# Kernel optimization log

Measured on AMD Instinct MI355X. Metric: run time of the kernel, lower is better.

The kernel has to match this reference:

```python
"""Hybrid bidirectional encoder trunk, two layers, applied to two request groups with shared weights.

Layer i uses token mixer (i mod 2): 0 = windowed grouped-query attention (+-128 tokens, ALiBi, per-head sink logit),
1 = 2-D neighbourhood attention over a GRID_W-wide token grid with a learned 2-D relative position bias.
In every layer 4 memory cross-attention heads run in parallel with the mixer heads (one combined input
projection, one output projection). Each layer is followed by a gated ConvFFN. Pre-RMSNorm, plain residuals,
final RMSNorm.

Inputs : x_prompt (BATCH, SEQ, D_MODEL), x_sample (DEC_BATCH, DEC_SEQ, D_MODEL),
         mem_prompt (BATCH, MEM_LEN, D_MODEL), mem_sample (DEC_BATCH, MEM_LEN, D_MODEL), weights.
Outputs: (y_prompt (BATCH, SEQ, D_MODEL), y_sample (DEC_BATCH, DEC_SEQ, D_MODEL)).
"""
import jax, jax.numpy as jnp
from jax import lax
import numpy as np

D_MODEL = 1024
BATCH = 32
SEQ = 2048
DEPTH = 2
DEC_BATCH = 1
DEC_SEQ = 16384

HEAD_DIM = 64
N_Q_HEADS = 12
N_KV_HEADS_A = 4
N_MEM_HEADS = 4
MEM_LEN = 256
WINDOW = 128
BLOCK = 128
GRID_W = 64
NA_ROWS_MAX = 8
NA_COLS = 16
D_FF = 2816
CONV_W = 3
EPS = 1e-6
NEG = -1e30
N_LAYERS_A = (DEPTH + 1) // 2
N_LAYERS_B = DEPTH // 2
Q_WIDTH = N_Q_HEADS * HEAD_DIM
KV_WIDTH_A = N_KV_HEADS_A * HEAD_DIM
MEM_WIDTH = N_MEM_HEADS * HEAD_DIM
IN_WIDTH_A = Q_WIDTH + 2 * KV_WIDTH_A + MEM_WIDTH
IN_WIDTH_B = 3 * Q_WIDTH + MEM_WIDTH
MIX_WIDTH = Q_WIDTH + MEM_WIDTH
RPB_ROWS = 2 * NA_ROWS_MAX - 1
RPB_COLS = 2 * NA_COLS - 1


def rms_norm(x, g):
    xf = x.astype(jnp.float32)
    y = xf * lax.rsqrt(jnp.mean(xf * xf, axis=-1, keepdims=True) + EPS)
    return (y * g.astype(jnp.float32)).astype(x.dtype)


def alibi_slopes(n):
    return jnp.asarray((2.0 ** (-8.0 * np.arange(1, n + 1, dtype=np.float32) / n)).astype(np.float32))


def window_gqa(q, k, v, sink):
    """q (B,T,Hq,d), k/v (B,T,Hkv,d), sink (Hq,) -> (B,T,Hq*d). Each query sees |t-s| <= WINDOW."""
    B, T, Hq, d = q.shape
    Hkv = k.shape[2]
    rep = Hq // Hkv
    nb = T // BLOCK
    kb_len = BLOCK + 2 * WINDOW
    kp = jnp.pad(k, ((0, 0), (WINDOW, WINDOW), (0, 0), (0, 0)))
    vp = jnp.pad(v, ((0, 0), (WINDOW, WINDOW), (0, 0), (0, 0)))
    qg = q.reshape(B, T, Hkv, rep, d)
    rel = jnp.arange(BLOCK)[:, None] - jnp.arange(kb_len)[None, :] + WINDOW
    in_window = jnp.abs(rel) <= WINDOW
    alibi = -alibi_slopes(Hq).reshape(Hkv, rep, 1, 1) * jnp.abs(rel).astype(jnp.float32)
    sink_f = sink.astype(jnp.float32).reshape(Hkv, rep, 1)
    scale = HEAD_DIM ** -0.5

    def one_block(j):
        start = j * BLOCK
        qb = lax.dynamic_slice_in_dim(qg, start, BLOCK, axis=1).astype(jnp.float32)
        kb = lax.dynamic_slice_in_dim(kp, start, kb_len, axis=1).astype(jnp.float32)
        vb = lax.dynamic_slice_in_dim(vp, start, kb_len, axis=1).astype(jnp.float32)
        s_pos = start - WINDOW + jnp.arange(kb_len)
        valid = in_window & ((s_pos >= 0) & (s_pos < T))[None, :]
        sc = jnp.einsum('bqgrd,bkgd->bgrqk', qb, kb) * scale + alibi
        sc = jnp.where(valid, sc, NEG)
        m = jnp.maximum(sc.max(axis=-1), sink_f)
        p = jnp.exp(sc - m[..., None])
        denom = p.sum(axis=-1) + jnp.exp(sink_f - m)
        o = jnp.einsum('bgrqk,bkgd->bqgrd', p, vb)
        o = o / jnp.transpose(denom, (0, 3, 1, 2))[..., None]
        return o.astype(q.dtype)

    out = lax.map(one_block, jnp.arange(nb))
    return jnp.moveaxis(out, 0, 1).reshape(B, T, Hq * d)


def neighbourhood_attn(q, k, v, rpb):
    """q/k/v (B,T,H,d), rpb (H,RPB_ROWS,RPB_COLS) -> (B,T,H*d). Token t sits at (t//GRID_W, t%GRID_W)."""
    B, T, H, d = q.shape
    rows = T // GRID_W
    kr = min(NA_ROWS_MAX, rows)
    qg = q.reshape(B, rows, GRID_W, H, d)
    kg = k.reshape(B, rows, GRID_W, H, d)
    vg = v.reshape(B, rows, GRID_W, H, d)
    cols = np.arange(GRID_W)
    c0 = np.clip(cols - NA_COLS // 2, 0, GRID_W - NA_COLS)
    col_idx = c0[:, None] + np.arange(NA_COLS)[None, :]
    dc = col_idx - cols[:, None]
    bias_cols = rpb.astype(jnp.float32)[:, :, dc + NA_COLS - 1]
    scale = HEAD_DIM ** -0.5

    def one_row(r):
        r0 = jnp.clip(r - kr // 2, 0, rows - kr)
        qr = lax.dynamic_index_in_dim(qg, r, axis=1, keepdims=False).astype(jnp.float32)
        kw = lax.dynamic_slice_in_dim(kg, r0, kr, axis=1)
        vw = lax.dynamic_slice_in_dim(vg, r0, kr, axis=1)
        kq = kw[:, :, col_idx].astype(jnp.float32)
        vq = vw[:, :, col_idx].astype(jnp.float32)
        dr = r0 + jnp.arange(kr) - r + NA_ROWS_MAX - 1
        bias = jnp.transpose(bias_cols[:, dr], (0, 2, 1, 3))
        sc = jnp.einsum('bchd,bicjhd->bhcij', qr, kq) * scale + bias[None]
        p = jax.nn.softmax(sc.reshape(B, H, GRID_W, kr * NA_COLS), axis=-1)
        p = p.reshape(B, H, GRID_W, kr, NA_COLS)
        o = jnp.einsum('bhcij,bicjhd->bchd', p, vq)
        return o.astype(q.dtype)

    out = lax.map(one_row, jnp.arange(rows))
    return jnp.moveaxis(out, 0, 1).reshape(B, T, H * d)


def memory_attn(qm, mem_n, w_mem_kv):
    """qm (B,T,Hm,d), mem_n (B,MEM_LEN,D) -> (B,T,Hm*d). Dense attention over the memory tokens."""
    B, T, Hm, d = qm.shape
    kv = mem_n @ w_mem_kv
    km, vm = jnp.split(kv, 2, axis=-1)
    km = km.reshape(B, -1, Hm, d).astype(jnp.float32)
    vm = vm.reshape(B, -1, Hm, d).astype(jnp.float32)
    sc = jnp.einsum('bthd,bmhd->bhtm', qm.astype(jnp.float32), km) * (HEAD_DIM ** -0.5)
    p = jax.nn.softmax(sc, axis=-1)
    o = jnp.einsum('bhtm,bmhd->bthd', p, vm)
    return o.reshape(B, T, Hm * d).astype(qm.dtype)


def conv_ffn(h, w_gate, w_up, conv_w, conv_b, w_down):
    """Gated MLP with a centred depthwise convolution (width CONV_W) on the gate branch before SiLU."""
    T = h.shape[1]
    g = h @ w_gate
    pad = CONV_W // 2
    gp = jnp.pad(g, ((0, 0), (pad, pad), (0, 0)))
    g = sum(gp[:, tap:tap + T] * conv_w[tap] for tap in range(CONV_W)) + conv_b
    return (jax.nn.silu(g) * (h @ w_up)) @ w_down


def trunk(x, mem, g_mix, g_mem, w_in_a, sink_a, w_in_b, rpb_b, w_mem_kv, w_o,
          g_ffn, w_gate, w_up, conv_w, conv_b, w_down, g_final):
    B, T, _ = x.shape
    for i in range(DEPTH):
        h = rms_norm(x, g_mix[i])
        mem_n = rms_norm(mem, g_mem[i])
        j = i // 2
        if i % 2 == 0:
            proj = h @ w_in_a[j]
            q, k, v, qm = jnp.split(proj, [Q_WIDTH, Q_WIDTH + KV_WIDTH_A, Q_WIDTH + 2 * KV_WIDTH_A], axis=-1)
            o_mix = window_gqa(q.reshape(B, T, N_Q_HEADS, HEAD_DIM),
                               k.reshape(B, T, N_KV_HEADS_A, HEAD_DIM),
                               v.reshape(B, T, N_KV_HEADS_A, HEAD_DIM), sink_a[j])
        else:
            proj = h @ w_in_b[j]
            q, k, v, qm = jnp.split(proj, [Q_WIDTH, 2 * Q_WIDTH, 3 * Q_WIDTH], axis=-1)
            o_mix = neighbourhood_attn(q.reshape(B, T, N_Q_HEADS, HEAD_DIM),
                                       k.reshape(B, T, N_Q_HEADS, HEAD_DIM),
                                       v.reshape(B, T, N_Q_HEADS, HEAD_DIM), rpb_b[j])
        o_mem = memory_attn(qm.reshape(B, T, N_MEM_HEADS, HEAD_DIM), mem_n, w_mem_kv[i])
        x = x + jnp.concatenate([o_mix, o_mem], axis=-1) @ w_o[i]
        h = rms_norm(x, g_ffn[i])
        x = x + conv_ffn(h, w_gate[i], w_up[i], conv_w[i], conv_b[i], w_down[i])
    return rms_norm(x, g_final)


def setup_inputs(seed: int = 0) -> dict:
    key = jax.random.key(seed)
    ks = jax.random.split(key, 20)
    f32 = jnp.float32

    def nrm(k, shape, scale):
        return jax.random.normal(k, shape, f32) * scale

    return {
        "x_prompt": nrm(ks[0], (BATCH, SEQ, D_MODEL), 1.0),
        "x_sample": nrm(ks[1], (DEC_BATCH, DEC_SEQ, D_MODEL), 1.0),
        "mem_prompt": nrm(ks[2], (BATCH, MEM_LEN, D_MODEL), 1.0),
        "mem_sample": nrm(ks[3], (DEC_BATCH, MEM_LEN, D_MODEL), 1.0),
        "g_mix": 1.0 + nrm(ks[4], (DEPTH, D_MODEL), 0.02),
        "g_mem": 1.0 + nrm(ks[5], (DEPTH, D_MODEL), 0.02),
        "w_in_a": nrm(ks[6], (N_LAYERS_A, D_MODEL, IN_WIDTH_A), D_MODEL ** -0.5),
        "sink_a": nrm(ks[7], (N_LAYERS_A, N_Q_HEADS), 0.5),
        "w_in_b": nrm(ks[8], (N_LAYERS_B, D_MODEL, IN_WIDTH_B), D_MODEL ** -0.5),
        "rpb_b": nrm(ks[9], (N_LAYERS_B, N_Q_HEADS, RPB_ROWS, RPB_COLS), 0.1),
        "w_mem_kv": nrm(ks[10], (DEPTH, D_MODEL, 2 * MEM_WIDTH), D_MODEL ** -0.5),
        "w_o": nrm(ks[11], (DEPTH, MIX_WIDTH, D_MODEL), MIX_WIDTH ** -0.5),
        "g_ffn": 1.0 + nrm(ks[12], (DEPTH, D_MODEL), 0.02),
        "w_gate": nrm(ks[13], (DEPTH, D_MODEL, D_FF), D_MODEL ** -0.5),
        "w_up": nrm(ks[14], (DEPTH, D_MODEL, D_FF), D_MODEL ** -0.5),
        "conv_w": nrm(ks[15], (DEPTH, CONV_W, D_FF), CONV_W ** -0.5),
        "conv_b": nrm(ks[16], (DEPTH, D_FF), 0.01),
        "w_down": nrm(ks[17], (DEPTH, D_FF, D_MODEL), D_FF ** -0.5),
        "g_final": 1.0 + nrm(ks[18], (D_MODEL,), 0.02),
    }


def reference(x_prompt, x_sample, mem_prompt, mem_sample, g_mix, g_mem, w_in_a, sink_a, w_in_b, rpb_b,
              w_mem_kv, w_o, g_ffn, w_gate, w_up, conv_w, conv_b, w_down, g_final):
    y_prompt = trunk(x_prompt, mem_prompt, g_mix, g_mem, w_in_a, sink_a, w_in_b, rpb_b, w_mem_kv, w_o,
                     g_ffn, w_gate, w_up, conv_w, conv_b, w_down, g_final)
    y_sample = trunk(x_sample, mem_sample, g_mix, g_mem, w_in_a, sink_a, w_in_b, rpb_b, w_mem_kv, w_o,
                     g_ffn, w_gate, w_up, conv_w, conv_b, w_down, g_final)
    return (y_prompt, y_sample)
```

## Files before the change

kernel.hip:

```cpp
#include <hip/hip_runtime.h>
#include <hip/hip_cooperative_groups.h>
#include <cstdio>
#include <cstdint>
namespace cg = cooperative_groups;

#ifndef PROBE_REP
#define PROBE_REP 0
#endif
#define NREP(k) (((PROBE_REP >> (k)) & 1) ? 2 : 1)
#ifndef MK_ONE_LAUNCH
#define MK_ONE_LAUNCH 1
#endif

namespace pg8 {
#define PG8_LAS __attribute__((address_space(3)))
typedef unsigned short bf16_t;
typedef short bf16x8 __attribute__((ext_vector_type(8)));
typedef float f32x4 __attribute__((ext_vector_type(4)));
typedef unsigned u32x4 __attribute__((ext_vector_type(4)));
typedef unsigned u32x2 __attribute__((ext_vector_type(2)));
constexpr int BM = 256, BK = 64, HALF = 128, HTB = HALF * BK * 2, STAGE_BYTES = 8 * HTB, NXCD = 8, WGM = 8;

__host__ __device__ __forceinline__ int lds_byte(int r, int c) { const int st = (r >> 4) * 2 + (c >> 5), rr = r & 15, cc = c & 31, ob = rr * 64 + cc * 2; return st * 1024 + (ob ^ (((ob >> 9) & 1) << 5)); }
__host__ __device__ __forceinline__ void stage_rc(int b, int& R, int& C) { const int st = b / 1024, sb = b % 1024, swz = sb ^ (((sb >> 9) & 1) << 5); R = (st >> 1) * 16 + swz / 64; C = (st & 1) * 32 + (swz % 64) / 2; }
// ... 12 lines not shown
        const int nig = WGM * nN, gid = wgid / nig, fm = gid * WGM, gsz = (nM - fm) < WGM ? (nM - fm) : WGM;
        u.pm = fm + ((wgid % nig) % gsz); u.pn = (wgid % nig) / gsz; return true;
    }
};

__device__ __forceinline__ unsigned cvt_pk_bf16(float lo, float hi) { unsigned r; asm volatile("v_cvt_pk_bf16_f32 %0, %1, %2" : "=v"(r) : "v"(lo), "v"(hi)); return r; }
__device__ __forceinline__ float rstd_of(const float* ss, int row) { const f32x4 p = *(const f32x4*)(ss + (size_t)row * 4); return __builtin_amdgcn_rsqf(((p[0] + p[1]) + (p[2] + p[3])) * (1.0f / 1024.0f) + 1e-6f); }


__device__ __forceinline__ u32x4 xchg8(const u32x4 v) {
    u32x4 r;
#pragma unroll
    for (int i = 0; i < 4; ++i) r[i] = (unsigned)__builtin_amdgcn_update_dpp(0, (int)v[i], 0x128, 0xf, 0xf, true);
    return r;
}
__device__ __forceinline__ u32x4 sel4(bool c, const u32x4 a, const u32x4 b) { u32x4 r; r.x = c ? a.x : b.x; r.y = c ? a.y : b.y; r.z = c ? a.z : b.z; r.w = c ? a.w : b.w; return r; }

struct EpiScaleBf16 {
    static constexpr bool PERM = true;
    bf16_t* O; int ldc; const float* ss;
    __device__ __forceinline__ void operator()(f32x4 (&acc)[2][2][4][2], const Unit& u, int wr, int wc, int fr, int fq) const {
        asm volatile("" : "+v"(fr), "+v"(fq)); asm volatile("" : "+s"(wr), "+s"(wc));
        const bool lo = fr < 8;
        const int row0 = u.pm * BM + wr * 64 + fr, col0 = u.pn * BM + wc * 64 + 8 * fq;
        bf16_t* base = O + (size_t)(u.pm * BM + wr * 64 + (fr & 7)) * ldc + col0 + (lo ? 0 : 32);
#pragma unroll
        for (int ai = 0; ai < 2; ++ai)
#pragma unroll
            for (int m = 0; m < 4; ++m) {
                const float rs = rstd_of(ss, row0 + ai * HALF + m * 16);
                u32x4 w[2];
#pragma unroll
                for (int bj = 0; bj < 2; ++bj) { const f32x4 v0 = acc[ai][bj][m][0] * rs, v1 = acc[ai][bj][m][1] * rs;
                    w[bj].x = cvt_pk_bf16(v0[0], v0[1]); w[bj].y = cvt_pk_bf16(v0[2], v0[3]); w[bj].z = cvt_pk_bf16(v1[0], v1[1]); w[bj].w = cvt_pk_bf16(v1[2], v1[3]); }
                const u32x4 y = xchg8(sel4(lo, w[1], w[0]));
                bf16_t* rp = base + (size_t)(ai * HALF + m * 16) * ldc;
                *(u32x4*)rp = sel4(lo, w[0], y);
                *(u32x4*)(rp + (size_t)8 * ldc) = sel4(lo, y, w[1]);
            }
    }
};

__device__ __forceinline__ f32x4 bf_lo4(unsigned w0, unsigned w1) { return (f32x4){__builtin_bit_cast(float, w0 << 16), __builtin_bit_cast(float, w0 & 0xffff0000u), __builtin_bit_cast(float, w1 << 16), __builtin_bit_cast(float, w1 & 0xffff0000u)}; }
struct EpiResid {
    static constexpr bool PERM = true;
    bf16_t* xb; float* ss; PG8_LAS float* red;
    __device__ __forceinline__ void operator()(f32x4 (&acc)[2][2][4][2], const Unit& u, int wr, int wc, int fr, int fq) const {
        asm volatile("" : "+v"(fr), "+v"(fq)); asm volatile("" : "+s"(wr), "+s"(wc));
        const bool lo = fr < 8;
        const int col0 = u.pn * BM + wc * 64 + 8 * fq;
        bf16_t* base = xb + (size_t)(u.pm * BM + wr * 64 + (fr & 7)) * 1024 + col0 + (lo ? 0 : 32);
#pragma unroll
        for (int ai = 0; ai < 2; ++ai)
#pragma unroll
            for (int m = 0; m < 4; ++m) {
                const int rl = ai * HALF + wr * 64 + m * 16 + fr;
                bf16_t* rp = base + (size_t)(ai * HALF + m * 16) * 1024;
                const u32x4 la = *(const u32x4*)rp, lb = *(const u32x4*)(rp + (size_t)8 * 1024);
                const u32x4 yi = xchg8(sel4(lo, lb, la));
                u32x4 xo[2]; xo[0] = sel4(lo, la, yi); xo[1] = sel4(lo, yi, lb);
                float sq = 0.f; u32x4 w[2];
#pragma unroll
                for (int bj = 0; bj < 2; ++bj) {
                    const f32x4 v0 = acc[ai][bj][m][0] + bf_lo4(xo[bj].x, xo[bj].y), v1 = acc[ai][bj][m][1] + bf_lo4(xo[bj].z, xo[bj].w);
                    sq += (v0[0] * v0[0] + v0[1] * v0[1]) + (v0[2] * v0[2] + v0[3] * v0[3]) + (v1[0] * v1[0] + v1[1] * v1[1]) + (v1[2] * v1[2] + v1[3] * v1[3]);
                    w[bj].x = cvt_pk_bf16(v0[0], v0[1]); w[bj].y = cvt_pk_bf16(v0[2], v0[3]); w[bj].z = cvt_pk_bf16(v1[0], v1[1]); w[bj].w = cvt_pk_bf16(v1[2], v1[3]);
                }
                const u32x4 yo = xchg8(sel4(lo, w[1], w[0]));
                *(u32x4*)rp = sel4(lo, w[0], yo); *(u32x4*)(rp + (size_t)8 * 1024) = sel4(lo, yo, w[1]);
                sq += __shfl_xor(sq, 16); sq += __shfl_xor(sq, 32);
                if (fq == 0) red[rl * 4 + wc] = sq;
            }
        asm volatile("s_waitcnt lgkmcnt(0)" ::: "memory"); __builtin_amdgcn_s_barrier(); asm volatile("" ::: "memory");
        const int tid = threadIdx.x;
        if (tid < 256) { const f32x4 p = *(const PG8_LAS f32x4*)(red + tid * 4); ss[(size_t)(u.pm * BM + tid) * 4 + u.pn] = (p[0] + p[1]) + (p[2] + p[3]); }
    }
};

struct EpiFinal {
    static constexpr bool PERM = true;
    const bf16_t* xb; float* xout; const float* gfin; float* xs; unsigned* cnt; PG8_LAS float* red;
    __device__ __forceinline__ void operator()(f32x4 (&acc)[2][2][4][2], const Unit& u, int wr, int wc, int fr, int fq) const {
        asm volatile("" : "+v"(fr), "+v"(fq)); asm volatile("" : "+s"(wr), "+s"(wc));
        const int col0 = u.pn * BM + wc * 64 + 8 * fq;
#pragma unroll
        for (int ai = 0; ai < 2; ++ai)
#pragma unroll
            for (int m = 0; m < 4; ++m) {
                const int rl = ai * HALF + wr * 64 + m * 16 + fr, row = u.pm * BM + rl;
                const bf16_t* xi = xb + (size_t)row * 1024 + col0;
                float sq = 0.f;
#pragma unroll
                for (int bj = 0; bj < 2; ++bj) {
                    const u32x4 xo = *(const u32x4*)(xi + bj * 32);
                    const f32x4 v0 = acc[ai][bj][m][0] + bf_lo4(xo.x, xo.y), v1 = acc[ai][bj][m][1] + bf_lo4(xo.z, xo.w);
                    sq += (v0[0] * v0[0] + v0[1] * v0[1]) + (v0[2] * v0[2] + v0[3] * v0[3]) + (v1[0] * v1[0] + v1[1] * v1[1]) + (v1[2] * v1[2] + v1[3] * v1[3]);
                    acc[ai][bj][m][0] = v0; acc[ai][bj][m][1] = v1;
                }
                sq += __shfl_xor(sq, 16); sq += __shfl_xor(sq, 32);
                if (fq == 0) red[rl * 4 + wc] = sq;
            }
        asm volatile("s_waitcnt lgkmcnt(0)" ::: "memory"); __builtin_amdgcn_s_barrier(); asm volatile("" ::: "memory");
        const int tid = threadIdx.x;
        unsigned* cw_ = cnt + 64 * u.pm;
        if (tid < 256) {
            const f32x4 p = *(const PG8_LAS f32x4*)(red + tid * 4);
            __hip_atomic_store(xs + (size_t)(u.pm * 4 + u.pn) * 256 + tid, (p[0] + p[1]) + (p[2] + p[3]), __ATOMIC_RELAXED, __HIP_MEMORY_SCOPE_AGENT);
            asm volatile("s_waitcnt vmcnt(0)" ::: "memory");
            if ((tid & 63) == 0) __hip_atomic_fetch_add(cw_, 1u, __ATOMIC_RELAXED, __HIP_MEMORY_SCOPE_AGENT);
        }
        if (tid < 64) {
            unsigned sp = 0u;
            while ((unsigned)__builtin_amdgcn_readfirstlane(__hip_atomic_load(cw_, __ATOMIC_RELAXED, __HIP_MEMORY_SCOPE_AGENT)) < 16u) { __builtin_amdgcn_s_sleep(2); if (++sp > (1u << 24)) break; }
            __builtin_amdgcn_fence(__ATOMIC_ACQUIRE, "agent");
        }
        asm volatile("s_waitcnt vmcnt(0) lgkmcnt(0)" ::: "memory"); __builtin_amdgcn_s_barrier(); asm volatile("" ::: "memory");
        if (tid < 256) {
            const float* xp = xs + (size_t)(u.pm * 4) * 256 + tid;
            const float t0 = __hip_atomic_load(xp, __ATOMIC_RELAXED, __HIP_MEMORY_SCOPE_AGENT), t1 = __hip_atomic_load(xp + 256, __ATOMIC_RELAXED, __HIP_MEMORY_SCOPE_AGENT),
                        t2 = __hip_atomic_load(xp + 512, __ATOMIC_RELAXED, __HIP_MEMORY_SCOPE_AGENT), t3 = __hip_atomic_load(xp + 768, __ATOMIC_RELAXED, __HIP_MEMORY_SCOPE_AGENT);
            red[1024 + tid] = __builtin_amdgcn_rsqf(((t0 + t1) + (t2 + t3)) * (1.0f / 1024.0f) + 1e-6f);
        }
        asm volatile("s_waitcnt lgkmcnt(0)" ::: "memory"); __builtin_amdgcn_s_barrier(); asm volatile("" ::: "memory");
        f32x4 gv[2][2];
#pragma unroll
        for (int bj = 0; bj < 2; ++bj) { gv[bj][0] = *(const f32x4*)(gfin + col0 + bj * 32); gv[bj][1] = *(const f32x4*)(gfin + col0 + bj * 32 + 4); }
#pragma unroll
        for (int ai = 0; ai < 2; ++ai)
#pragma unroll
            for (int m = 0; m < 4; ++m) {
                const int rl = ai * HALF + wr * 64 + m * 16 + fr, row = u.pm * BM + rl;
                const float rs = red[1024 + rl];
                float* xo = xout + (size_t)row * 1024 + col0;
#pragma unroll
                for (int bj = 0; bj < 2; ++bj) { *(f32x4*)(xo + bj * 32) = acc[ai][bj][m][0] * rs * gv[bj][0]; *(f32x4*)(xo + bj * 32 + 4) = acc[ai][bj][m][1] * rs * gv[bj][1]; }
            }
    }
};

struct EpiGateUp {
    static constexpr bool PERM = true;
    bf16_t* act; const float* ss; const float* cw; const float* cb; float* sb; PG8_LAS float* edge;
    __device__ __forceinline__ void operator()(f32x4 (&acc)[2][2][4][2], const Unit& u, int wr, int wc, int fr, int fq) const {
        asm volatile("" : "+v"(fr), "+v"(fq)); asm volatile("" : "+s"(wr), "+s"(wc));
        const int slot0 = wc * 32 + 8 * fq, fcol0 = u.pn * 128 + slot0;
#pragma unroll
        for (int ai = 0; ai < 2; ++ai)
#pragma unroll
            for (int m = 0; m < 4; ++m) {
                const float rs = rstd_of(ss, u.pm * BM + ai * HALF + wr * 64 + m * 16 + fr);
#pragma unroll
                for (int bj = 0; bj < 2; ++bj)
#pragma unroll
                    for (int n = 0; n < 2; ++n) acc[ai][bj][m][n] = acc[ai][bj][m][n] * rs;
            }
        PG8_LAS float* eB = edge + slot0, * eT = edge + 17 * 128 + slot0;
        if (fr == 0 || fr == 15) {
            PG8_LAS float* e0 = (fr == 15 ? eB + 128 : eT) + wr * 4 * 128;
#pragma unroll
            for (int ai = 0; ai < 2; ++ai)
#pragma unroll
                for (int m = 0; m < 4; ++m) { *(PG8_LAS f32x4*)(e0 + (ai * 8 + m) * 128) = acc[ai][0][m][0]; *(PG8_LAS f32x4*)(e0 + (ai * 8 + m) * 128 + 4) = acc[ai][0][m][1]; }
        }
        asm volatile("s_waitcnt lgkmcnt(0)" ::: "memory"); __builtin_amdgcn_s_barrier(); asm volatile("" ::: "memory");
        const PG8_LAS float* rB = eB + wr * 4 * 128, * rT = eT + (wr * 4 + 1) * 128;
        const int rowb = u.pm * BM + wr * 64 + fr;
        u32x2 keep[2][4];
#pragma unroll
        for (int n = 0; n < 2; ++n) {
            const f32x4 w0 = *(const f32x4*)(cw + fcol0 + 4 * n), w1 = *(const f32x4*)(cw + 2816 + fcol0 + 4 * n), w2 = *(const f32x4*)(cw + 5632 + fcol0 + 4 * n), bb = *(const f32x4*)(cb + fcol0 + 4 * n);
#pragma unroll
            for (int ai = 0; ai < 2; ++ai)
#pragma unroll
                for (int m = 0; m < 4; ++m) {
                    const f32x4 ep = *(const PG8_LAS f32x4*)(rB + (ai * 8 + m) * 128 + 4 * n), en = *(const PG8_LAS f32x4*)(rT + (ai * 8 + m) * 128 + 4 * n);
                    f32x4 cv, av;
#pragma unroll
                    for (int e = 0; e < 4; ++e) {
                        const float g = acc[ai][0][m][n][e];
                        const float up = __builtin_bit_cast(float, __builtin_amdgcn_update_dpp(0, __builtin_bit_cast(int, g), 0x111, 0xf, 0xf, true));
                        const float dn = __builtin_bit_cast(float, __builtin_amdgcn_update_dpp(0, __builtin_bit_cast(int, g), 0x101, 0xf, 0xf, true));
                        const float prev = (fr == 0) ? ep[e] : up, next = (fr == 15) ? en[e] : dn;
                        const float c = w0[e] * prev + w1[e] * g + w2[e] * next + bb[e];
                        const float sg = __builtin_amdgcn_rcpf(1.0f + __builtin_amdgcn_exp2f(-1.4426950408889634f * c));
                        cv[e] = c; av[e] = c * sg * acc[ai][1][m][n][e];
                    }
                    const bool seam = (ai == 0 && m == 0) ? (wr == 0 && fr == 0) : ((ai == 1 && m == 3) ? (wr == 1 && fr == 15) : false);
                    if (seam) {
                        float* s = sb + (size_t)((u.pm * 2 + ai) * 3) * 2816 + fcol0 + 4 * n;
                        *(f32x4*)(s) = acc[ai][0][m][n]; *(f32x4*)(s + 2816) = cv; *(f32x4*)(s + 5632) = acc[ai][1][m][n];
                    }
                    {
                        u32x2 w; w.x = cvt_pk_bf16(av[0], av[1]); w.y = cvt_pk_bf16(av[2], av[3]);
                        if (n == 0) keep[ai][m] = w;
                        else if (!seam) { u32x4 w4; w4.x = keep[ai][m].x; w4.y = keep[ai][m].y; w4.z = w.x; w4.w = w.y; *(u32x4*)(act + ilv_off(rowb + ai * HALF + m * 16, fcol0, 2816)) = w4; }
                    }
                }
        }
    }
};

template <class Epi, class Sched, bool ALIGN_EPI = true, bool SP2 = true>
__device__ __forceinline__ void gemm_phase(PG8_LAS unsigned char* lds, const Gemm g, const Sched& S, const Epi& E) {
    int tid = threadIdx.x; asm volatile("" : "+v"(tid));
    const int wid = __builtin_amdgcn_readfirstlane(tid >> 6), lane = tid & 63, wr = wid >> 2, wc = wid & 3, fr = lane & 15, fq = lane >> 4;
    const int K = g.K, nt = K / BK;
    unsigned voffA[2], voffB[2];
#pragma unroll
    for (int i = 0; i < 2; ++i) { int R, C; stage_rc(tid * 16 + i * 8192, R, C); const int Rb = Epi::PERM ? (64 * (R >> 5) + perm32(R & 31)) : R;
        voffA[i] = g.ailv ? (unsigned)ilv_off(R, C, K) * 2u : (unsigned)(R * K + C) * 2u; voffB[i] = (unsigned)(Rb * K + C) * 2u; }
    const size_t kstep = (size_t)(BK * 2), kstepA = g.ailv ? 2 * kstep : kstep;
    const size_t hstepA = (size_t)HALF * K * 2, hstepB = (size_t)32 * K * 2;
    const size_t tstep = 2 * hstepA;
    const unsigned ldsw = (unsigned)wid * 1024u;
    const int aoff = lds_byte(wr * 64 + fr, fq * 8), boff = lds_byte(wc * 32 + fr, fq * 8);
#define PG8_SA(b, h) (((b) * 2 + (h)) * HTB)
#define PG8_SB(b, h) ((4 + (b) * 2 + (h)) * HTB)
#define PG8_STAGE(bufoff, gbase, voff) do { _Pragma("unroll") for (int _i = 0; _i < 2; ++_i) \
// ... 148 lines not shown
__device__ __forceinline__ unsigned xb_add(unsigned* p, unsigned v) { return __hip_atomic_fetch_add(p, v, __ATOMIC_RELAXED, __HIP_MEMORY_SCOPE_AGENT); }
__device__ __forceinline__ unsigned xb_xcc_id() { return (unsigned)__builtin_amdgcn_s_getreg((3 << 11) | 20) & 0xFu; }
#define XB_SPIN(cond, bar) do { unsigned _sp = 0; while (cond) { __builtin_amdgcn_s_sleep(1); \
    if ((++_sp & 255u) == 0u) { if (xb_ld(&(bar)[XB_TMO])) break; if (_sp > XB_SPIN_CAP) { atomicAdd(&(bar)[XB_TMO], 1u); break; } } } } while (0)
__device__ __forceinline__ void xcd_barrier_complete(unsigned* bar, unsigned x, unsigned& nloc, unsigned& nx) {
    const unsigned G = gridDim.x * gridDim.y * gridDim.z;
    unsigned sum, cnt, mine, sp = 0u;
    for (;;) {
        sum = 0u; cnt = 0u; mine = 0u;
#pragma unroll
        for (unsigned j = 0; j < 16; ++j) { const unsigned c = xb_ld(&bar[XB_XCNT(j)]); sum += c; cnt += (c > 0u) ? 1u : 0u; mine = (j == x) ? c : mine; }
        if (sum == G) break;
        __builtin_amdgcn_s_sleep(1);
        if ((++sp & 255u) == 0u) { if (xb_ld(&bar[XB_TMO])) break; if (sp > XB_SPIN_CAP) { atomicAdd(&bar[XB_TMO], 1u); break; } }
    }
    nloc = mine > 0u ? mine : 1u; nx = cnt > 0u ? cnt : 1u;
}
__device__ __forceinline__ void xcd_barrier(unsigned* bar, volatile __attribute__((address_space(3))) unsigned* st) {
    asm volatile("s_waitcnt vmcnt(0)" ::: "memory");
    __syncthreads();
    if (threadIdx.x == 0) {
        const unsigned x = xb_xcc_id();
        __builtin_amdgcn_s_waitcnt(0);
        unsigned nloc = st[0], nx = st[1];
        if (nloc == 0u) { xcd_barrier_complete(bar, x, nloc, nx); st[0] = nloc; st[1] = nx; }
        const unsigned old = xb_add(&bar[XB_XSUB(x)], 1u);
        const unsigned gen = old / nloc;
        if (old + 1u == (gen + 1u) * nloc) {
            __builtin_amdgcn_fence(__ATOMIC_RELEASE, "agent");
            asm volatile("s_waitcnt vmcnt(0)" ::: "memory");
            const unsigned og = xb_add(&bar[XB_TOP], 1u);
            const unsigned tg = og / nx;
            if (og + 1u == (tg + 1u) * nx) xb_add(&bar[XB_TOPGEN], 1u);
            else XB_SPIN(xb_ld(&bar[XB_TOPGEN]) == tg, bar);
            __builtin_amdgcn_fence(__ATOMIC_ACQUIRE, "agent");
            xb_add(&bar[XB_XGEN(x)], 1u);
            asm volatile("s_waitcnt vmcnt(0)" ::: "memory");
        } else {
            XB_SPIN(xb_ld(&bar[XB_XGEN(x)]) == gen, bar);
            __builtin_amdgcn_fence(__ATOMIC_ACQUIRE, "agent");
            asm volatile("s_waitcnt vmcnt(0)" ::: "memory");
        }
    }
    __syncthreads();
}

__device__ __forceinline__ void p0_transpose_item(const float* W, int K, int N, bf16* WT, int row_off, int mode, const float* gain, LAS float* scr, int item, int lane) {
    const int nblk = N / 32, kb = item / nblk, nb = item % nblk, k0 = 64 * kb, n0 = 32 * nb;
#pragma unroll 8
    for (int i = 0; i < 32; ++i) { const int kk = 2 * i + (lane >> 5); float v = W[(size_t)(k0 + kk) * N + n0 + (lane & 31)]; if (gain) v *= gain[k0 + kk]; scr[kk * 33 + (lane & 31)] = v; }
    asm volatile("s_waitcnt lgkmcnt(0)" ::: "memory");
    const int c = lane & 7;
    const int drow0 = (mode == 0) ? row_off + n0 : (n0 / 128) * 256 + ((n0 % 128) / 32) * 64 + (mode - 1) * 32;
#pragma unroll
    for (int j = 0; j < 4; ++j) { const int n = (lane >> 3) + 8 * j; const LAS float* s = scr + (8 * c) * 33 + n;
        u32x4 o; o.x = pk2(s[0 * 33], s[1 * 33]); o.y = pk2(s[2 * 33], s[3 * 33]); o.z = pk2(s[4 * 33], s[5 * 33]); o.w = pk2(s[6 * 33], s[7 * 33]);
        *(u32x4*)(WT + (size_t)(drow0 + n) * K + k0 + 8 * c) = o; }
    asm volatile("s_waitcnt lgkmcnt(0)" ::: "memory");
}
__device__ __forceinline__ void row_to_bf16(const float* xrow, bf16* orow, float* ssrow, int lane) {
    const f32x4* xr = (const f32x4*)xrow + lane;
    f32x4 v[4]; float s = 0.f;
#pragma unroll
    for (int j = 0; j < 4; ++j) { v[j] = xr[64 * j]; s += (v[j].x * v[j].x + v[j].y * v[j].y) + (v[j].z * v[j].z + v[j].w * v[j].w); }
    s = wave_sum(s);
    u32x2* o8 = (u32x2*)orow + lane;
#pragma unroll
    for (int j = 0; j < 4; ++j) { u32x2 w; w.x = pk2(v[j].x, v[j].y); w.y = pk2(v[j].z, v[j].w); o8[64 * j] = w; }
    if (lane == 0) *(f32x4*)ssrow = (f32x4){s, 0.f, 0.f, 0.f};
}

struct Args {
    const float* in[19]; float* out; unsigned char* ws; int ph_lo, ph_hi;
};

constexpr float LOG2E = 1.4426950408889634f;
constexpr float CSC = 0.125f * LOG2E;
#define MFMA32(a, b, c) __builtin_amdgcn_mfma_f32_32x32x16_bf16((a), (b), (c), 0, 0, 0)
__device__ __forceinline__ int crow(int i, int hi) { return (i & 3) + 8 * (i >> 2) + 4 * hi; }

template <int UN> struct VRegs { u32x4 a[UN], b[UN]; };
template <int UN> __device__ __forceinline__ void vt_load(VRegs<UN>& R, const bf16* Vbase, int pitch, int gk0, int kl_lo, int kl_hi) {
    const int npair = (kl_hi - kl_lo) >> 1, total = npair * 8;
#pragma unroll
    for (int uu = 0; uu < UN; ++uu) {
        const int idx = threadIdx.x + uu * NWAVES * 64;
        if (idx < total) {
            const int c = idx / npair, p = idx - c * npair, kl = kl_lo + 2 * p;
            const bf16* src = Vbase + (size_t)(gk0 + kl) * pitch + 8 * c;
            R.a[uu] = *(const u32x4*)src; R.b[uu] = *(const u32x4*)(src + pitch);
        }
    }
}
template <int UN> __device__ __forceinline__ void vt_store(const VRegs<UN>& R, LAS unsigned char* vt, int VS, int kl_lo, int kl_hi) {
    const int npair = (kl_hi - kl_lo) >> 1, total = npair * 8, rs = VS / 2;
#pragma unroll
    for (int uu = 0; uu < UN; ++uu) {
        const int idx = threadIdx.x + uu * NWAVES * 64;
        if (idx < total) {
            const int c = idx / npair, p = idx - c * npair, kl = kl_lo + 2 * p;
            LAS unsigned* dst = (LAS unsigned*)(vt + ((size_t)(8 * c) * VS + kl) * 2);
#pragma unroll
            for (int i = 0; i < 4; ++i) {
                dst[(2 * i) * rs] = (R.a[uu][i] & 0xffffu) | (R.b[uu][i] << 16);
                dst[(2 * i + 1) * rs] = (R.a[uu][i] >> 16) | (R.b[uu][i] & 0xffff0000u);
            }
        }
    }
}
template <int UN> struct KRegs { u32x4 a[UN]; };
template <int UN> __device__ __forceinline__ void kt_load(KRegs<UN>& R, const bf16* Kbase, int pitch, int gk0, int kl_lo, int kl_hi) {
    const int total = (kl_hi - kl_lo) * 8;
#pragma unroll
    for (int uu = 0; uu < UN; ++uu) {
        const int idx = threadIdx.x + uu * NWAVES * 64;
        if (idx < total) { const int kl = kl_lo + (idx >> 3), c = idx & 7; R.a[uu] = *(const u32x4*)(Kbase + (size_t)(gk0 + kl) * pitch + 8 * c); }
    }
}
template <int UN> __device__ __forceinline__ void kt_store(const KRegs<UN>& R, LAS unsigned char* kt, int kl_lo, int kl_hi) {
    const int total = (kl_hi - kl_lo) * 8;
#pragma unroll
    for (int uu = 0; uu < UN; ++uu) {
        const int idx = threadIdx.x + uu * NWAVES * 64;
        if (idx < total) { const int kl = kl_lo + (idx >> 3), c = idx & 7; *(LAS u32x4*)(kt + kl * 128 + ((c ^ ((kl >> 1) & 7)) << 4)) = R.a[uu]; }
    }
}
__device__ __forceinline__ void load_kfrag_lds(bf16x8 (&f)[4], const LAS unsigned char* kt, int kl  , int hi) {
    const LAS unsigned char* p = kt + kl * 128; const int sw = (kl >> 1) & 7;
#pragma unroll
    for (int ks = 0; ks < 4; ++ks) f[ks] = *(const LAS bf16x8*)(p + (((2 * ks + hi) ^ sw) << 4));
}
__device__ __forceinline__ void load_frag4(bf16x8 (&f)[4], const bf16* p) {
#pragma unroll
    for (int ks = 0; ks < 4; ++ks) f[ks] = *(const bf16x8*)(p + 16 * ks);
}
__device__ __forceinline__ void attn_step(f32x16& s, float& m, float& l, f32x16 (&o)[2], const LAS unsigned char* vt, int VSb, int kb0, int lane) {
    float mxa = fmaxf(fmaxf(s[0], s[1]), s[2]), mxb = fmaxf(fmaxf(s[3], s[4]), s[5]);
    mxa = fmaxf(fmaxf(mxa, s[6]), s[7]); mxb = fmaxf(fmaxf(mxb, s[8]), s[9]); mxa = fmaxf(fmaxf(mxa, s[10]), s[11]); mxb = fmaxf(fmaxf(mxb, s[12]), s[13]); mxa = fmaxf(fmaxf(mxa, s[14]), s[15]);
    float mx = fmaxf(mxa, mxb);
    mx = fmaxf(mx, __shfl_xor(mx, 32));
    if (__any(mx > m + 8.0f)) {
        const float mn = fmaxf(m, mx);
        const float corr = __builtin_amdgcn_exp2f(m - mn);
        m = mn; l = l * corr;
#pragma unroll
        for (int d = 0; d < 2; ++d) o[d] = o[d] * corr;
    }
    float sum = 0.f;
#pragma unroll
    for (int i = 0; i < 16; ++i) { s[i] = __builtin_amdgcn_exp2f(s[i] - m); sum += s[i]; }
    sum += __shfl_xor(sum, 32);
    l = l + sum;
    bf16x8 pb[2];
#pragma unroll
    for (int st = 0; st < 2; ++st) {
        u32x4 w; w.x = pg8::cvt_pk_bf16(s[8 * st + 0], s[8 * st + 1]); w.y = pg8::cvt_pk_bf16(s[8 * st + 2], s[8 * st + 3]); w.z = pg8::cvt_pk_bf16(s[8 * st + 4], s[8 * st + 5]); w.w = pg8::cvt_pk_bf16(s[8 * st + 6], s[8 * st + 7]);
        pb[st] = __builtin_bit_cast(bf16x8, w);
    }
    const int dl = lane & 31, hi = lane >> 5;
#pragma unroll
    for (int db = 0; db < 2; ++db)
#pragma unroll
        for (int st = 0; st < 2; ++st) {
            const LAS unsigned char* p = vt + (size_t)(32 * db + dl) * VSb + (size_t)(kb0 + 16 * st + 4 * hi) * 2;
            const s16x4 a0 = *(const LAS s16x4*)p, a1 = *(const LAS s16x4*)(p + 16);
            const bf16x8 a = __builtin_shufflevector(a0, a1, 0, 1, 2, 3, 4, 5, 6, 7);
            o[db] = MFMA32(a, pb[st], o[db]);
        }
}
__device__ __forceinline__ void store_o(const f32x16 (&o)[2], float l, bf16* orow, int hi) {
    const float inv = 1.0f / l;
#pragma unroll
    for (int db = 0; db < 2; ++db)
#pragma unroll
        for (int ig = 0; ig < 4; ++ig) {
            u32x2 w; w.x = pg8::cvt_pk_bf16(o[db][4 * ig] * inv, o[db][4 * ig + 1] * inv); w.y = pg8::cvt_pk_bf16(o[db][4 * ig + 2] * inv, o[db][4 * ig + 3] * inv);
            *(u32x2*)(orow + 32 * db + 8 * ig + 4 * hi) = w;
        }
}
__device__ __forceinline__ void tile_seq(int pm, int& seq, int& jb, int& T, int& seqbase) {
    if (pm < 256) { seq = pm >> 3; jb = pm & 7; T = 2048; seqbase = seq * 2048; } else { seq = 32; jb = pm - 256; T = 16384; seqbase = MPROMPT; }
}

__device__ __forceinline__ void window_chunk(const LAS unsigned char* vt, int VSb, const LAS unsigned char* kt, const bf16x8 (&qf)[4], bf16* O, int seqbase, int T, int jb, int g, int r, int qc, float sink, int lane) {
    const int q = lane & 31, hi = lane >> 5, hq = 3 * g + r, t0 = 256 * jb + 32 * qc, t = t0 + q;
    const float slope2 = exp2f(-8.0f * (float)(hq + 1) / 12.0f) * LOG2E;
    float m = sink * LOG2E, l = 1.0f;
    f32x16 o[2];
#pragma unroll
    for (int i = 0; i < 16; ++i) { o[0][i] = 0.f; o[1][i] = 0.f; }
    const int kb_lo = (t0 / 32 - 4) > 0 ? (t0 / 32 - 4) : 0, kb_hi = (t0 / 32 + 4) < (T / 32 - 1) ? (t0 / 32 + 4) : (T / 32 - 1);
    for (int kb = kb_lo; kb <= kb_hi; ++kb) {
        const int kbl = 32 * kb - 256 * jb + 128;
        bf16x8 kf[4]; load_kfrag_lds(kf, kt, kbl + q, hi);
        f32x16 s;
#pragma unroll
        for (int i = 0; i < 16; ++i) s[i] = 0.f;
#pragma unroll
        for (int ks = 0; ks < 4; ++ks) s = MFMA32(kf[ks], qf[ks], s);
        const float base = (float)(t - 32 * kb - 4 * hi);
#pragma unroll
        for (int i = 0; i < 16; ++i) { const float d = base - (float)((i & 3) + 8 * (i >> 2)); s[i] = fmaf(s[i], CSC, -slope2 * fabsf(d)); }
        if (kb == t0 / 32 - 4 || kb == t0 / 32 + 4) {
#pragma unroll
            for (int i = 0; i < 16; ++i) { const float d = base - (float)((i & 3) + 8 * (i >> 2)); if (fabsf(d) > 128.0f) s[i] = -INFINITY; }
        }
        attn_step(s, m, l, o, vt, VSb, kbl, lane);
    }
    store_o(o, l, O + (size_t)(seqbase + t) * 1024 + hq * 64, hi);
}
__device__ __forceinline__ void mem_chunk(const LAS unsigned char* vt, int VSb, const LAS unsigned char* kt, const bf16x8 (&qf)[4], bf16* obase, int row0, int lane) {
    const int q = lane & 31, hi = lane >> 5;
    float m = -1e30f, l = 0.f;
    f32x16 o[2];
#pragma unroll
    for (int i = 0; i < 16; ++i) { o[0][i] = 0.f; o[1][i] = 0.f; }
    for (int kb = 0; kb < 8; ++kb) {
        bf16x8 kf[4]; load_kfrag_lds(kf, kt, 32 * kb + q, hi);
        f32x16 s;
#pragma unroll
        for (int i = 0; i < 16; ++i) s[i] = 0.f;
#pragma unroll
        for (int ks = 0; ks < 4; ++ks) s = MFMA32(kf[ks], qf[ks], s);
#pragma unroll
        for (int i = 0; i < 16; ++i) s[i] = s[i] * CSC;
        attn_step(s, m, l, o, vt, VSb, 32 * kb, lane);
    }
    store_o(o, l, obase + (size_t)(row0 + q) * 1024, hi);
}
__device__ __forceinline__ void na_chunk(const LAS unsigned char* vt, int VSb, const LAS float* rpbL, const bf16* kptr  , bf16* optr  ,
                                         const bf16x8 (&qf)[4], bf16x8 (&kf)[4], bf16x8 (&kf1)[4], int row_q, int c, int col0, int r0q, int kr_lo, int kr_hi, int klo, int lane) {
    const int hi = lane >> 5;
    int c0 = c - 8; c0 = c0 < 0 ? 0 : c0; c0 = c0 > 48 ? 48 : c0;
    float m = -1e30f, l = 0.f;
    f32x16 o[2];
#pragma unroll
    for (int i = 0; i < 16; ++i) { o[0][i] = 0.f; o[1][i] = 0.f; }
    int dcc[16];
#pragma unroll
    for (int ii = 0; ii < 16; ++ii) { const int kc = col0 + crow(ii, hi); dcc[ii] = ((unsigned)(kc - c0) < 16u) ? (kc - c + 15) : 31; }
    bf16x8 kn[4];
#define NA_BLOCK(KF) do { \
        f32x16 s; \
        _Pragma("unroll") for (int ii = 0; ii < 16; ++ii) s[ii] = 0.f; \
        _Pragma("unroll") for (int ks = 0; ks < 4; ++ks) s = MFMA32(KF[ks], qf[ks], s); \
        const int br = ((unsigned)(kr - r0q) < 8u) ? (kr - row_q + 7) : 15;     \
        const LAS float* brow = rpbL + br * 32; \
        _Pragma("unroll") for (int ii = 0; ii < 16; ++ii) s[ii] = fmaf(s[ii], CSC, brow[dcc[ii]]); \
        attn_step(s, m, l, o, vt, VSb, (kr - klo) * 64 + col0, lane); } while (0)
#define NA_LOAD(KF) do { if (kr + 2 <= kr_hi) load_frag4(KF, kptr + (size_t)(kr + 2 - kr_lo) * 64 * 2560); } while (0)
    for (int kr = kr_lo;;) {
        NA_LOAD(kn);  NA_BLOCK(kf);  if (++kr > kr_hi) break;
        NA_LOAD(kf);  NA_BLOCK(kf1); if (++kr > kr_hi) break;
        NA_LOAD(kf1); NA_BLOCK(kn);  if (++kr > kr_hi) break;
    }
#undef NA_BLOCK
#undef NA_LOAD
    store_o(o, l, optr, hi);
}

#define LDS_BARRIER() do { asm volatile("s_waitcnt lgkmcnt(0)" ::: "memory"); __builtin_amdgcn_s_barrier(); asm volatile("" ::: "memory"); } while (0)
constexpr int MEM_KT_OFF = 34816;
__device__ __forceinline__ void mem_units(LAS unsigned char* lds, const bf16* proj, int qpitch, int qcol, const bf16* mkv, int layer, bf16* O, int wave, int lane, int vcu) {
    const int N = NTILE * 4, G = gridDim.x;
    VRegs<2> VR; KRegs<4> KR; bf16x8 qn[4];
    const int ql = (lane & 31), qh = 8 * (lane >> 5);
    if (vcu < N) { const int hm = vcu / NTILE, pm = vcu - hm * NTILE; int seq, jb, T, seqbase; tile_seq(pm, seq, jb, T, seqbase);
        vt_load<2>(VR, mkv + layer * 512 + 256 + hm * 64, 1024, seq * 256, 0, 256); kt_load<4>(KR, mkv + layer * 512 + hm * 64, 1024, seq * 256, 0, 256);
        load_frag4(qn, proj + qcol + hm * 64 + (size_t)(pm * 256 + 32 * wave + ql) * qpitch + qh); }
    for (int u = vcu; u < N; u += G) {
        const int hm = u / NTILE, pm = u - hm * NTILE; int seq, jb, T, seqbase; tile_seq(pm, seq, jb, T, seqbase);
        bf16x8 qf[4];
#pragma unroll
        for (int ks = 0; ks < 4; ++ks) qf[ks] = qn[ks];
        LDS_BARRIER();
        vt_store<2>(VR, lds, 260, 0, 256); kt_store<4>(KR, lds + MEM_KT_OFF, 0, 256);
        LDS_BARRIER();
        const int un = u + G;
        if (un < N) { const int hm2 = un / NTILE, pm2 = un - hm2 * NTILE; int seq2, jb2, T2, sb2; tile_seq(pm2, seq2, jb2, T2, sb2);
            vt_load<2>(VR, mkv + layer * 512 + 256 + hm2 * 64, 1024, seq2 * 256, 0, 256); kt_load<4>(KR, mkv + layer * 512 + hm2 * 64, 1024, seq2 * 256, 0, 256);
            load_frag4(qn, proj + qcol + hm2 * 64 + (size_t)(pm2 * 256 + 32 * wave + ql) * qpitch + qh); }
        mem_chunk(lds, 260 * 2, lds + MEM_KT_OFF, qf, O + 768 + hm * 64, pm * 256 + 32 * wave, lane);
    }
}

#define LOAD_ARGS() \
    const CAS Args* ap_ = (const CAS Args*)__builtin_amdgcn_kernarg_segment_ptr(); asm volatile("" : "+s"(ap_)); \
    unsigned char* ws = ap_->ws; float* out = ap_->out; (void)out; \
    bf16* WinA = (bf16*)(ws + WS_WINA); bf16* WinB = (bf16*)(ws + WS_WINB); bf16* Wmkv = (bf16*)(ws + WS_WMKV); bf16* Wo = (bf16*)(ws + WS_WO); bf16* Wgu = (bf16*)(ws + WS_WGU); bf16* Wd = (bf16*)(ws + WS_WD); \
    float* SS = (float*)(ws + WS_SS); float* SSM = (float*)(ws + WS_SSM); bf16* MB = (bf16*)(ws + WS_MB); bf16* MKV = (bf16*)(ws + WS_MKV); float* SB = (float*)(ws + WS_SB); \
    bf16* XB = (bf16*)(ws + WS_XB); bf16* PROJ = (bf16*)(ws + WS_PROJ); bf16* OB = (bf16*)(ws + WS_O); bf16* ACT = (bf16*)(ws + WS_ACT); \
    (void)WinA; (void)WinB; (void)Wmkv; (void)Wo; (void)Wgu; (void)Wd; (void)SS; (void)SSM; (void)MB; (void)MKV; (void)SB; (void)XB; (void)PROJ; (void)OB; (void)ACT;
#define ARG(k) (ap_->in[k])
template <int layer>
__device__ __forceinline__ void layer_phases(LAS unsigned char* lds, LAS float* ldsx, const int lo, const int hi_ph, const int G, const int bx) {
    int tid = threadIdx.x; asm volatile("" : "+v"(tid));
    const int lane = tid & 63, wave = __builtin_amdgcn_readfirstlane(tid >> 6);
#define IN(k) (lo <= (k) && (k) < hi_ph)
#define SEAM(k) do { if (IN(k) && IN((k) + 1)) { if ((k) == 0) cg::this_grid().sync(); else { const CAS Args* apb_ = (const CAS Args*)__builtin_amdgcn_kernarg_segment_ptr(); asm volatile("" : "+s"(apb_)); xcd_barrier((unsigned*)(apb_->ws + WS_CTL), (volatile LAS unsigned*)(lds + MISC_OFF)); } } } while (0)
        const int pb = 1 + 6 * layer;
        const int NP = layer == 0 ? 1536 : 2560;
        if (IN(pb)) {
            LOAD_ARGS();
            for (int rep = 0; rep < NREP(1); ++rep)
            { pg8::Gemm g{XB, layer == 0 ? WinA : WinB, MTOK, NP, D, 0}; pg8::StaticOrder S; S.init(MTOK, NP, G, bx);
              pg8::EpiScaleBf16 E{PROJ, NP, SS};
              pg8::gemm_phase<pg8::EpiScaleBf16, pg8::StaticOrder>(lds, g, S, E); }
            { pg8::Gemm g{MB, Wmkv + (size_t)layer * 512 * 1024, MMEM, 512, D, 0}; pg8::StaticOrder S; S.init(MMEM, 512, G, (bx + G / 2) % G);
              pg8::EpiScaleBf16 E{MKV + layer * 512, 1024, SSM};
// ... 207 lines not shown
```

Baseline: 4.850 ms.

## Coalesce final-norm epilogue I/O, cheapen index division, simplify ALiBi bias math

```diff
diff --git a/kernel.hip b/kernel.hip
--- a/kernel.hip
+++ b/kernel.hip
@@ -118,17 +118,21 @@
     const bf16_t* xb; float* xout; const float* gfin; float* xs; unsigned* cnt; PG8_LAS float* red;
     __device__ __forceinline__ void operator()(f32x4 (&acc)[2][2][4][2], const Unit& u, int wr, int wc, int fr, int fq) const {
         asm volatile("" : "+v"(fr), "+v"(fq)); asm volatile("" : "+s"(wr), "+s"(wc));
+        const bool lo = fr < 8;
         const int col0 = u.pn * BM + wc * 64 + 8 * fq;
 #pragma unroll
         for (int ai = 0; ai < 2; ++ai)
 #pragma unroll
             for (int m = 0; m < 4; ++m) {
-                const int rl = ai * HALF + wr * 64 + m * 16 + fr, row = u.pm * BM + rl;
-                const bf16_t* xi = xb + (size_t)row * 1024 + col0;
+                const int rl = ai * HALF + wr * 64 + m * 16 + fr;
+                const bf16_t* rp = xb + (size_t)(u.pm * BM + wr * 64 + (fr & 7) + ai * HALF + m * 16) * 1024 + col0 + (lo ? 0 : 32);
+                const u32x4 la = *(const u32x4*)rp, lb = *(const u32x4*)(rp + (size_t)8 * 1024);
+                const u32x4 yi = xchg8(sel4(lo, lb, la));
+                u32x4 xo2[2]; xo2[0] = sel4(lo, la, yi); xo2[1] = sel4(lo, yi, lb);
                 float sq = 0.f;
 #pragma unroll
                 for (int bj = 0; bj < 2; ++bj) {
-                    const u32x4 xo = *(const u32x4*)(xi + bj * 32);
+                    const u32x4 xo = xo2[bj];
                     const f32x4 v0 = acc[ai][bj][m][0] + bf_lo4(xo.x, xo.y), v1 = acc[ai][bj][m][1] + bf_lo4(xo.z, xo.w);
                     sq += (v0[0] * v0[0] + v0[1] * v0[1]) + (v0[2] * v0[2] + v0[3] * v0[3]) + (v1[0] * v1[0] + v1[1] * v1[1]) + (v1[2] * v1[2] + v1[3] * v1[3]);
                     acc[ai][bj][m][0] = v0; acc[ai][bj][m][1] = v1;
@@ -165,11 +169,17 @@
         for (int ai = 0; ai < 2; ++ai)
 #pragma unroll
             for (int m = 0; m < 4; ++m) {
-                const int rl = ai * HALF + wr * 64 + m * 16 + fr, row = u.pm * BM + rl;
+                const int rl = ai * HALF + wr * 64 + m * 16 + fr;
                 const float rs = red[1024 + rl];
-                float* xo = xout + (size_t)row * 1024 + col0;
-#pragma unroll
-                for (int bj = 0; bj < 2; ++bj) { *(f32x4*)(xo + bj * 32) = acc[ai][bj][m][0] * rs * gv[bj][0]; *(f32x4*)(xo + bj * 32 + 4) = acc[ai][bj][m][1] * rs * gv[bj][1]; }
+                float* xo = xout + (size_t)(u.pm * BM + wr * 64 + (fr & 7) + ai * HALF + m * 16) * 1024 + col0 + (lo ? 0 : 4);
+#pragma unroll
+                for (int bj = 0; bj < 2; ++bj) {
+                    const f32x4 w0 = acc[ai][bj][m][0] * rs * gv[bj][0], w1 = acc[ai][bj][m][1] * rs * gv[bj][1];
+                    const u32x4 u0 = __builtin_bit_cast(u32x4, w0), u1 = __builtin_bit_cast(u32x4, w1);
+                    const u32x4 y = xchg8(sel4(lo, u1, u0));
+                    *(u32x4*)(xo + bj * 32) = sel4(lo, u0, y);
+                    *(u32x4*)(xo + (size_t)8 * 1024 + bj * 32) = sel4(lo, y, u1);
+                }
             }
     }
 };
@@ -484,11 +494,12 @@
 template <int UN> struct VRegs { u32x4 a[UN], b[UN]; };
 template <int UN> __device__ __forceinline__ void vt_load(VRegs<UN>& R, const bf16* Vbase, int pitch, int gk0, int kl_lo, int kl_hi) {
     const int npair = (kl_hi - kl_lo) >> 1, total = npair * 8;
+    const unsigned rcp = (1u << 24) / (unsigned)npair + 1u;
 #pragma unroll
     for (int uu = 0; uu < UN; ++uu) {
         const int idx = threadIdx.x + uu * NWAVES * 64;
         if (idx < total) {
-            const int c = idx / npair, p = idx - c * npair, kl = kl_lo + 2 * p;
+            const int c = (int)(((unsigned)idx * rcp) >> 24), p = idx - c * npair, kl = kl_lo + 2 * p;
             const bf16* src = Vbase + (size_t)(gk0 + kl) * pitch + 8 * c;
             R.a[uu] = *(const u32x4*)src; R.b[uu] = *(const u32x4*)(src + pitch);
         }
@@ -496,11 +507,12 @@
 }
 template <int UN> __device__ __forceinline__ void vt_store(const VRegs<UN>& R, LAS unsigned char* vt, int VS, int kl_lo, int kl_hi) {
     const int npair = (kl_hi - kl_lo) >> 1, total = npair * 8, rs = VS / 2;
+    const unsigned rcp = (1u << 24) / (unsigned)npair + 1u;
 #pragma unroll
     for (int uu = 0; uu < UN; ++uu) {
         const int idx = threadIdx.x + uu * NWAVES * 64;
         if (idx < total) {
-            const int c = idx / npair, p = idx - c * npair, kl = kl_lo + 2 * p;
+            const int c = (int)(((unsigned)idx * rcp) >> 24), p = idx - c * npair, kl = kl_lo + 2 * p;
             LAS unsigned* dst = (LAS unsigned*)(vt + ((size_t)(8 * c) * VS + kl) * 2);
 #pragma unroll
             for (int i = 0; i < 4; ++i) {
@@ -536,10 +548,12 @@
 #pragma unroll
     for (int ks = 0; ks < 4; ++ks) f[ks] = *(const bf16x8*)(p + 16 * ks);
 }
+template <bool RAW = false>
 __device__ __forceinline__ void attn_step(f32x16& s, float& m, float& l, f32x16 (&o)[2], const LAS unsigned char* vt, int VSb, int kb0, int lane) {
     float mxa = fmaxf(fmaxf(s[0], s[1]), s[2]), mxb = fmaxf(fmaxf(s[3], s[4]), s[5]);
     mxa = fmaxf(fmaxf(mxa, s[6]), s[7]); mxb = fmaxf(fmaxf(mxb, s[8]), s[9]); mxa = fmaxf(fmaxf(mxa, s[10]), s[11]); mxb = fmaxf(fmaxf(mxb, s[12]), s[13]); mxa = fmaxf(fmaxf(mxa, s[14]), s[15]);
     float mx = fmaxf(mxa, mxb);
+    if constexpr (RAW) mx *= CSC;
     mx = fmaxf(mx, __shfl_xor(mx, 32));
     if (__any(mx > m + 8.0f)) {
         const float mn = fmaxf(m, mx);
@@ -550,7 +564,7 @@
     }
     float sum = 0.f;
 #pragma unroll
-    for (int i = 0; i < 16; ++i) { s[i] = __builtin_amdgcn_exp2f(s[i] - m); sum += s[i]; }
+    for (int i = 0; i < 16; ++i) { s[i] = __builtin_amdgcn_exp2f(RAW ? fmaf(s[i], CSC, -m) : s[i] - m); sum += s[i]; }
     sum += __shfl_xor(sum, 32);
     l = l + sum;
     bf16x8 pb[2];
@@ -601,8 +615,14 @@
 #pragma unroll
         for (int ks = 0; ks < 4; ++ks) s = MFMA32(kf[ks], qf[ks], s);
         const float base = (float)(t - 32 * kb - 4 * hi);
-#pragma unroll
-        for (int i = 0; i < 16; ++i) { const float d = base - (float)((i & 3) + 8 * (i >> 2)); s[i] = fmaf(s[i], CSC, -slope2 * fabsf(d)); }
+        if (kb != t0 / 32) {
+            const float ks = (kb < t0 / 32) ? slope2 : -slope2, A = -ks * base;
+#pragma unroll
+            for (int i = 0; i < 16; ++i) s[i] = fmaf(s[i], CSC, fmaf((float)((i & 3) + 8 * (i >> 2)), ks, A));
+        } else {
+#pragma unroll
+            for (int i = 0; i < 16; ++i) { const float d = base - (float)((i & 3) + 8 * (i >> 2)); s[i] = fmaf(s[i], CSC, -slope2 * fabsf(d)); }
+        }
         if (kb == t0 / 32 - 4 || kb == t0 / 32 + 4) {
 #pragma unroll
             for (int i = 0; i < 16; ++i) { const float d = base - (float)((i & 3) + 8 * (i >> 2)); if (fabsf(d) > 128.0f) s[i] = -INFINITY; }
@@ -624,9 +644,7 @@
         for (int i = 0; i < 16; ++i) s[i] = 0.f;
 #pragma unroll
         for (int ks = 0; ks < 4; ++ks) s = MFMA32(kf[ks], qf[ks], s);
-#pragma unroll
-        for (int i = 0; i < 16; ++i) s[i] = s[i] * CSC;
-        attn_step(s, m, l, o, vt, VSb, 32 * kb, lane);
+        attn_step<true>(s, m, l, o, vt, VSb, 32 * kb, lane);
     }
     store_o(o, l, obase + (size_t)(row0 + q) * 1024, hi);
 }
```

Measured after the change: 4.779 ms. About the same (-1.5%).
